# Kernel tuning notes

Hardware: AMD Instinct MI355X
Metric: run time of the kernel (lower is better)

Reference implementation:

```python
"""One inference step of a 2-layer hybrid decoder trunk with parallel head groups (Hymba-style).

Every layer: RMSNorm -> ONE combined input projection whose columns are partitioned among three
causal token mixers running side by side on the same normalised input:
  A  Conformer convolution module: GLU -> causal depthwise conv (width 31) -> LayerNorm over channels -> swish
  B  short gated convolution: B * conv_w3(C * x_in)
  C  chunked gMLP spatial gating: u * (W_s_masked @ LN(v) + b) inside 128-position chunks, per head
the three group outputs are concatenated and sent through ONE output projection, residual add;
then RMSNorm -> dense SwiGLU FFN -> residual add. One final RMSNorm.

Inputs:
  x_prompt      (BATCH, SEQ, D_MODEL)        new sequences, positions 0..SEQ-1
  x_sample      (DEC_BATCH, DEC_SEQ, D_MODEL) new tokens at positions PAST_LEN..PAST_LEN+DEC_SEQ-1
  state_conv_a  (DEPTH, DEC_BATCH, 30, C_A)   last 30 GLU rows feeding mixer A's depthwise conv
  state_conv_b  (DEPTH, DEC_BATCH, 2, C_B)    last 2 gated rows (C * x_in) feeding mixer B's conv
  weights (stacked over DEPTH where per-layer)
Outputs (tuple):
  y_prompt            (BATCH, SEQ, D_MODEL)
  y_sample            (DEC_BATCH, DEC_SEQ, D_MODEL)
  new_conv_a_prompt   (DEPTH, BATCH, 30, C_A)
  new_conv_b_prompt   (DEPTH, BATCH, 2, C_B)
  new_conv_a_sample   (DEPTH, DEC_BATCH, 30, C_A)
  new_conv_b_sample   (DEPTH, DEC_BATCH, 2, C_B)
  new_chunk_v_sample  (DEPTH, DEC_BATCH, DEC_SEQ, C_C)  normalised v rows of the new chunk (mixer C)
"""
import jax, jax.numpy as jnp
from jax import lax

D_MODEL = 1024
BATCH = 8
SEQ = 2048
DEPTH = 2
DEC_BATCH = 128
DEC_SEQ = 1

C_A = 3 * D_MODEL // 8
C_B = 3 * D_MODEL // 8
C_C = D_MODEL - C_A - C_B
N_HEADS_C = 4
HEAD_DIM_C = C_C // N_HEADS_C
D_MIX = C_A + C_B + C_C
K_A = 31
K_B = 3
CHUNK = 128
D_FF = -(-8 * D_MODEL // (3 * 256)) * 256
D_IN = 2 * C_A + 3 * C_B + 2 * C_C
EPS = 1e-6
SPLITS = (C_A, 2 * C_A, 2 * C_A + C_B, 2 * C_A + 2 * C_B, 2 * C_A + 3 * C_B, 2 * C_A + 3 * C_B + C_C)


def rmsnorm(x, g):
    xf = x.astype(jnp.float32)
    r = lax.rsqrt(jnp.mean(xf * xf, axis=-1, keepdims=True) + EPS)
    return (xf * r).astype(x.dtype) * g


def layernorm(x, g, b):
    xf = x.astype(jnp.float32)
    mu = jnp.mean(xf, axis=-1, keepdims=True)
    var = jnp.mean(jnp.square(xf - mu), axis=-1, keepdims=True)
    return ((xf - mu) * lax.rsqrt(var + EPS)).astype(x.dtype) * g + b


def causal_dwconv(xh, w):
    return lax.conv_general_dilated(
        xh, w[:, None, :].astype(xh.dtype), window_strides=(1,), padding='VALID',
        dimension_numbers=('NWC', 'WIO', 'NWC'), feature_group_count=xh.shape[-1])


def chunk_spatial(v, w_s, b_s):
    n, L, _ = v.shape
    n_chunks = -(-L // CHUNK)
    vp = jnp.pad(v, ((0, 0), (0, n_chunks * CHUNK - L), (0, 0)))
    vp = vp.reshape(n, n_chunks, CHUNK, N_HEADS_C, HEAD_DIM_C)
    mask = jnp.tril(jnp.ones((CHUNK, CHUNK), dtype=w_s.dtype))
    out = jnp.einsum('hts,ncshd->ncthd', w_s * mask, vp) + jnp.transpose(b_s)[None, None, :, :, None]
    return out.reshape(n, n_chunks * CHUNK, C_C)[:, :L]


def mixer(h, buf_a, buf_b, w_in, dw_a, dw_a_bias, ln_a_g, ln_a_b, conv_b_w, ln_c_g, ln_c_b, w_s, b_s, w_o):
    z = h @ w_in
    a_val, a_gate, b_x, b_b, b_c, c_u, c_v = jnp.split(z, SPLITS, axis=-1)
    hist_a = jnp.concatenate([buf_a, a_val * jax.nn.sigmoid(a_gate)], axis=1)
    ya = jax.nn.silu(layernorm(causal_dwconv(hist_a, dw_a) + dw_a_bias, ln_a_g, ln_a_b))
    hist_b = jnp.concatenate([buf_b, b_c * b_x], axis=1)
    yb = b_b * causal_dwconv(hist_b, conv_b_w)
    u = jax.nn.gelu(c_u)
    vn = layernorm(jax.nn.gelu(c_v), ln_c_g, ln_c_b)
    yc = u * chunk_spatial(vn, w_s, b_s)
    out = jnp.concatenate([ya, yb, yc], axis=-1) @ w_o
    return out, hist_a[:, -(K_A - 1):], hist_b[:, -(K_B - 1):], vn


def trunk(x, bufs_a, bufs_b, norm_mix_g, w_in, dw_a, dw_a_bias, ln_a_g, ln_a_b, conv_b_w,
          ln_c_g, ln_c_b, w_s, b_s, w_o, norm_ffn_g, w_ffn_in, w_ffn_out, norm_final_g):
    new_a, new_b, new_v = [], [], []
    for i in range(DEPTH):
        m, ba, bb, vn = mixer(rmsnorm(x, norm_mix_g[i]), bufs_a[i], bufs_b[i], w_in[i], dw_a[i],
                              dw_a_bias[i], ln_a_g[i], ln_a_b[i], conv_b_w[i], ln_c_g[i], ln_c_b[i],
                              w_s[i], b_s[i], w_o[i])
        x = x + m
        gate, up = jnp.split(rmsnorm(x, norm_ffn_g[i]) @ w_ffn_in[i], 2, axis=-1)
        x = x + (jax.nn.silu(gate) * up) @ w_ffn_out[i]
        new_a.append(ba)
        new_b.append(bb)
        new_v.append(vn)
    return rmsnorm(x, norm_final_g), new_a, new_b, new_v


def setup_inputs(seed: int = 0) -> dict:
    key = jax.random.key(seed)
    ks = jax.random.split(key, 24)
    f32 = jnp.float32
    nrm = lambda k, shape, s: jax.random.normal(k, shape, f32) * s
    return {
        "x_prompt": nrm(ks[0], (BATCH, SEQ, D_MODEL), 1.0),
        "x_sample": nrm(ks[1], (DEC_BATCH, DEC_SEQ, D_MODEL), 1.0),
        "state_conv_a": nrm(ks[2], (DEPTH, DEC_BATCH, K_A - 1, C_A), 0.5),
        "state_conv_b": nrm(ks[3], (DEPTH, DEC_BATCH, K_B - 1, C_B), 0.5),
        "norm_mix_g": 1.0 + nrm(ks[4], (DEPTH, D_MODEL), 0.02),
        "w_in": nrm(ks[5], (DEPTH, D_MODEL, D_IN), D_MODEL ** -0.5),
        "dw_a": nrm(ks[6], (DEPTH, K_A, C_A), K_A ** -0.5),
        "dw_a_bias": nrm(ks[7], (DEPTH, C_A), 0.02),
        "ln_a_g": 1.0 + nrm(ks[8], (DEPTH, C_A), 0.02),
        "ln_a_b": nrm(ks[9], (DEPTH, C_A), 0.02),
        "conv_b_w": nrm(ks[10], (DEPTH, K_B, C_B), K_B ** -0.5),
        "ln_c_g": 1.0 + nrm(ks[11], (DEPTH, C_C), 0.02),
        "ln_c_b": nrm(ks[12], (DEPTH, C_C), 0.02),
        "w_s": nrm(ks[13], (DEPTH, N_HEADS_C, CHUNK, CHUNK), 0.5 * CHUNK ** -0.5),
        "b_s": 1.0 + nrm(ks[14], (DEPTH, N_HEADS_C, CHUNK), 0.02),
        "w_o": nrm(ks[15], (DEPTH, D_MIX, D_MODEL), D_MIX ** -0.5),
        "norm_ffn_g": 1.0 + nrm(ks[16], (DEPTH, D_MODEL), 0.02),
        "w_ffn_in": nrm(ks[17], (DEPTH, D_MODEL, 2 * D_FF), D_MODEL ** -0.5),
        "w_ffn_out": nrm(ks[18], (DEPTH, D_FF, D_MODEL), D_FF ** -0.5),
        "norm_final_g": 1.0 + nrm(ks[19], (D_MODEL,), 0.02),
    }


def reference(x_prompt, x_sample, state_conv_a, state_conv_b, norm_mix_g, w_in, dw_a, dw_a_bias,
              ln_a_g, ln_a_b, conv_b_w, ln_c_g, ln_c_b, w_s, b_s, w_o, norm_ffn_g, w_ffn_in,
              w_ffn_out, norm_final_g):
    weights = (norm_mix_g, w_in, dw_a, dw_a_bias, ln_a_g, ln_a_b, conv_b_w, ln_c_g, ln_c_b,
               w_s, b_s, w_o, norm_ffn_g, w_ffn_in, w_ffn_out, norm_final_g)
    zeros_a = jnp.zeros((DEPTH, x_prompt.shape[0], K_A - 1, C_A), x_prompt.dtype)
    zeros_b = jnp.zeros((DEPTH, x_prompt.shape[0], K_B - 1, C_B), x_prompt.dtype)
    y_prompt, pa, pb, _ = trunk(x_prompt, zeros_a, zeros_b, *weights)
    y_sample, sa, sb, sv = trunk(x_sample, state_conv_a, state_conv_b, *weights)
    new_conv_a_prompt = jnp.stack(pa, axis=0)
    new_conv_b_prompt = jnp.stack(pb, axis=0)
    new_conv_a_sample = jnp.stack(sa, axis=0)
    new_conv_b_sample = jnp.stack(sb, axis=0)
    new_chunk_v_sample = jnp.stack(sv, axis=0)
    return (y_prompt, y_sample, new_conv_a_prompt, new_conv_b_prompt, new_conv_a_sample, new_conv_b_sample, new_chunk_v_sample)
```

## Files before the change

### kernel.hip

```cpp
#include <hip/hip_runtime.h>
#include <hip/hip_cooperative_groups.h>
#include <cstdio>
#include <cstdint>
namespace cg = cooperative_groups;
namespace pg8 {
#define PG8_LAS __attribute__((address_space(3)))
typedef unsigned short bf16_t;
typedef short bf16x8 __attribute__((ext_vector_type(8)));
typedef float f32x4 __attribute__((ext_vector_type(4)));
typedef unsigned u32x4 __attribute__((ext_vector_type(4)));
constexpr int BM = 256, BK = 64, HALF = 128, HTB = HALF * BK * 2  , STAGE_BYTES = 8 * HTB, NXCD = 8, WGM = 8;

__host__ __device__ __forceinline__ int lds_byte(int r, int c) { const int st = (r >> 4) * 2 + (c >> 5), rr = r & 15, cc = c & 31, ob = rr * 64 + cc * 2; return st * 1024 + (ob ^ (((ob >> 9) & 1) << 5)); }
__host__ __device__ __forceinline__ void stage_rc(int b, int& R, int& C) { const int st = b / 1024, sb = b % 1024, swz = sb ^ (((sb >> 9) & 1) << 5); R = (st >> 1) * 16 + swz / 64; C = (st & 1) * 32 + (swz % 64) / 2; }
__host__ __device__ __forceinline__ int perm32(int rho) { const int n = rho >> 4, i = rho & 15; return 8 * (i >> 2) + 4 * n + (i & 3); }

struct Unit { int pm, pn; };
struct Gemm { const bf16_t* A; const bf16_t* Bt; int M, N, K; };

struct StaticOrder {
    int nM, nN, nwg, G, c;
    __host__ __device__ void init(int M, int N, int G_, int c_) { nM = M / BM; nN = N / BM; nwg = nM * nN; G = G_; c = c_; }
    __host__ __device__ bool next(int i, Unit& u) const {
        const long L = (long)i * G + c; if (L >= nwg) return false;
// ... 91 lines not shown
            PG8_BAR; PG8_WAIT_L(0); PG8_MMA(0, 1, At, B1); PG8_BAR;
            PG8_LDA(At, 1, 1); PG8_STAGE(PG8_SA(1, 0), a3, voffA);
            PG8_BAR; PG8_WAIT_L(0); PG8_MMA(1, 0, At, B0); PG8_BAR; PG8_SCHED;
            PG8_STAGE(PG8_SB(1, 1), b3 + hstep, voffB);
            PG8_WAIT_V(6); PG8_BAR; PG8_MMA(1, 1, At, B1); PG8_BAR;
            }
        }
        if constexpr (ALIGN_EPI) { if (wr == 0) PG8_BAR; }
        if constexpr (!Epi::AFTER_DRAIN) { E(acc, cur, wr, wc, fr, fq); S.done(cur); }
        if (!has_next) break;
#pragma unroll
        for (int a = 0; a < 2; ++a)
#pragma unroll
            for (int b = 0; b < 2; ++b)
#pragma unroll
                for (int m = 0; m < 4; ++m)
#pragma unroll
                    for (int n = 0; n < 2; ++n) acc[a][b][m][n] = (f32x4){0.f, 0.f, 0.f, 0.f};
        cur = nxt; cA = nA; cB = nB; ++ui;
        if constexpr (ALIGN_EPI) { if (wr == 1) PG8_BAR; }
    }
    PG8_WAIT_V(0);
    if constexpr (!ALIGN_EPI) { if (wr == 0) PG8_BAR; }
    PG8_BAR;
    if constexpr (Epi::AFTER_DRAIN) { E.fused(acc, cur, wr, wc, fr, fq, lds, wid, lane); S.done(cur); }
#undef PG8_SA
#undef PG8_SB
#undef PG8_STAGE
#undef PG8_LDA
#undef PG8_LDB
#undef PG8_MMA
#undef PG8_WAIT_V
#undef PG8_WAIT_L
#undef PG8_BAR
#undef PG8_SCHED
}
}

namespace mk {
using pg8::bf16_t; using pg8::f32x4; using pg8::u32x4; using pg8::Unit; using pg8::cvt_pk_bf16;
#define LAS __attribute__((address_space(3)))
typedef unsigned u32x2 __attribute__((ext_vector_type(2)));
typedef float f32x2 __attribute__((ext_vector_type(2)));

constexpr int D = 1024, MP = 16384, MS = 128, MR = MP + MS, MT = 16640, SEQ = 2048, NSEQ = 8, DEPTH = 2;
constexpr int CA = 384, CB = 384, CC = 256, DIN = 2432, DINP = 2560, DFF = 2816, NFI = 5632, KA = 31;
constexpr int ZW = 1664, Z_GLU = 0, Z_GB = 384, Z_BB = 768, Z_U = 1152, Z_GV = 1408;
constexpr float EPS = 1e-6f;
constexpr int NWAVES = 8, NT = 512;
constexpr int LDS_BYTES = 147456;

constexpr size_t MiB = 1u << 20;
constexpr size_t WS_SSQ = 1 * MiB;
constexpr size_t WS_W = 2 * MiB, W_LAYER = 24 * MiB;
constexpr size_t WO_OFF = (size_t)DINP * D * 2, WFI_OFF = WO_OFF + (size_t)D * D * 2, WFO_OFF = WFI_OFF + (size_t)NFI * D * 2;
static_assert(WFO_OFF + (size_t)D * DFF * 2 <= W_LAYER, "weights fit");
constexpr size_t WS_XS0 = 50 * MiB;
constexpr size_t WS_XB = 51 * MiB;
constexpr size_t WS_X = 84 * MiB;
constexpr size_t WS_Z = 149 * MiB;
constexpr size_t WS_Y = 202 * MiB;
constexpr size_t WS_ACT = 149 * MiB;
constexpr size_t WS_END = 256 * MiB;
static_assert(WS_XB + (size_t)MT * D * 2 <= WS_X && WS_X + (size_t)MT * D * 4 <= WS_Z && WS_Z + (size_t)MT * ZW * 2 <= WS_Y && WS_Y + (size_t)MT * D * 2 <= WS_END && WS_ACT + (size_t)MT * DFF * 2 <= WS_END, "ws map");

constexpr size_t O_YP = 0, O_YS = O_YP + (size_t)MP * D, O_NCAP = O_YS + (size_t)MS * D, O_NCBP = O_NCAP + (size_t)DEPTH * NSEQ * 30 * CA,
                 O_NCAS = O_NCBP + (size_t)DEPTH * NSEQ * 2 * CB, O_NCBS = O_NCAS + (size_t)DEPTH * MS * 30 * CA, O_NCVS = O_NCBS + (size_t)DEPTH * MS * 2 * CB,
                 O_END = O_NCVS + (size_t)DEPTH * MS * CC;

__device__ __forceinline__ float frcp(float x) { return __builtin_amdgcn_rcpf(x); }
__device__ __forceinline__ float fexp(float x) { return __builtin_amdgcn_exp2f(x * 1.44269504089f); }
__device__ __forceinline__ float sigm(float x) { return frcp(1.f + fexp(-x)); }
__device__ __forceinline__ float silu(float x) { return x * sigm(x); }
__device__ __forceinline__ float gelu_t(float x) { const float t = 1.5957691216f * (x + 0.044715f * x * x * x); return x * sigm(t); }
__device__ __forceinline__ float frsq(float x) { return __builtin_amdgcn_rsqf(x); }
__device__ __forceinline__ float bflo(unsigned w) { return __uint_as_float(w << 16); }
__device__ __forceinline__ float bfhi(unsigned w) { return __uint_as_float(w & 0xffff0000u); }
__device__ __forceinline__ float bf1(bf16_t b) { return __uint_as_float((unsigned)b << 16); }
__device__ __forceinline__ float wave_sum(float v) {
#pragma unroll
    for (int o = 1; o < 64; o <<= 1) v += __shfl_xor(v, o);
    return v;
}

struct EpiIn {
    static constexpr bool PERM = true, AFTER_DRAIN = false;
    bf16_t* Z; const float* ssq;
    __device__ __forceinline__ void operator()(const f32x4 (&acc)[2][2][4][2], const Unit& u, int wr, int wc, int fr, int fq) const {
        const int row0 = u.pm * 256 + wr * 64 + fr, pn = u.pn, cl = wc * 32 + 8 * fq;
#pragma unroll
        for (int ai = 0; ai < 2; ++ai)
#pragma unroll
            for (int m = 0; m < 4; ++m) {
                const int row = row0 + ai * 128 + m * 16;
                const float rs = frsq(ssq[row] * (1.f / 1024.f) + EPS);
                bf16_t* zr = Z + (size_t)row * ZW;
                if (pn < 6) {
                    float v[8];
#pragma unroll
                    for (int n = 0; n < 2; ++n)
#pragma unroll
                        for (int i = 0; i < 4; ++i) { const float a = acc[ai][0][m][n][i] * rs, b = acc[ai][1][m][n][i] * rs; v[4 * n + i] = (pn < 3) ? a * sigm(b) : a * b; }
                    u32x4 w; w.x = cvt_pk_bf16(v[0], v[1]); w.y = cvt_pk_bf16(v[2], v[3]); w.z = cvt_pk_bf16(v[4], v[5]); w.w = cvt_pk_bf16(v[6], v[7]);
                    *(u32x4*)(zr + 128 * pn + cl) = w;
                } else {
#pragma unroll
// ... 113 lines not shown
    asm volatile("s_waitcnt vmcnt(0)" ::: "memory");
    __syncthreads();
    if (threadIdx.x == 0) {
        unsigned* bar = b.bar;
        __builtin_amdgcn_s_waitcnt(0);
        unsigned nloc = b.st[0], nx = b.st[1];
        if (nloc == 0u) { xcd_barrier_complete(bar, b.x, nloc, nx); b.st[0] = nloc; b.st[1] = nx; }
        const unsigned old = xb_add(&bar[XB_XSUB(b.x)], 1u);
        const unsigned gen = old / nloc;
        if (old + 1u == (gen + 1u) * nloc) {
            __builtin_amdgcn_fence(__ATOMIC_RELEASE, "agent");
            asm volatile("s_waitcnt vmcnt(0)" ::: "memory");
            const unsigned og = xb_add(&bar[XB_TOP], 1u);
            const unsigned tg = og / nx;
            if (og + 1u == (tg + 1u) * nx) xb_add(&bar[XB_TOPGEN], 1u);
            else XB_SPIN(xb_ld(&bar[XB_TOPGEN]) == tg, bar);
            __builtin_amdgcn_fence(__ATOMIC_ACQUIRE, "agent");
            xb_add(&bar[XB_XGEN(b.x)], 1u);
            asm volatile("s_waitcnt vmcnt(0)" ::: "memory");
        } else {
            XB_SPIN(xb_ld(&bar[XB_XGEN(b.x)]) == gen, bar);
            __builtin_amdgcn_fence(__ATOMIC_ACQUIRE, "agent");
            asm volatile("s_waitcnt vmcnt(0)" ::: "memory");
        }
    }
    __syncthreads();
}

__device__ __forceinline__ Fr relaunder(const Fr& F0) { Fr F = F0; int t = threadIdx.x; asm volatile("" : "+v"(t)); F.tid = t; F.lane = t & 63; F.wave = __builtin_amdgcn_readfirstlane(t >> 6); return F; }
__device__ __forceinline__ int map_row(int mode, int n) {
    if (mode == 0) return n;
    if (mode == 1) {
        if (n < 768) { const int half = n >= 384, j = n - 384 * half; return 256 * (j >> 7) + 128 * half + (j & 127); }
        if (n < 1152) { const int j = n - 768; return 768 + 256 * (j >> 7) + (j & 127); }
        if (n < 1536) return n + 384;
        if (n < 1920) { const int j = n - 1536; return 768 + 256 * (j >> 7) + 128 + (j & 127); }
        return n;
    }
    { const int half = n >= DFF, j = n - DFF * half; return 256 * (j >> 7) + 128 * half + (j & 127); }
}
__device__ __forceinline__ unsigned pk2(float lo, float hi) { return cvt_pk_bf16(lo, hi); }
__device__ __forceinline__ void p0_transpose_item(const float* W, int K, int N, bf16_t* WT, int mode, const float* g, LAS float* scr, int item, int lane) {
    const int nblk = N / 32, kb = item / nblk, nb = item % nblk, k0 = 64 * kb, n0 = 32 * nb;
#pragma unroll 8
    for (int i = 0; i < 32; ++i) { const int kk = 2 * i + (lane >> 5); float w = W[(size_t)(k0 + kk) * N + n0 + (lane & 31)]; if (g) w *= g[k0 + kk]; scr[kk * 33 + (lane & 31)] = w; }
    asm volatile("s_waitcnt lgkmcnt(0)" ::: "memory");
    const int c = lane & 7;
#pragma unroll
    for (int j = 0; j < 4; ++j) { const int n = (lane >> 3) + 8 * j; const LAS float* s = scr + (8 * c) * 33 + n;
        u32x4 o; o.x = pk2(s[0 * 33], s[1 * 33]); o.y = pk2(s[2 * 33], s[3 * 33]); o.z = pk2(s[4 * 33], s[5 * 33]); o.w = pk2(s[6 * 33], s[7 * 33]);
        *(u32x4*)(WT + (size_t)map_row(mode, n0 + n) * K + k0 + 8 * c) = o; }
    asm volatile("s_waitcnt lgkmcnt(0)" ::: "memory");
}
__device__ __forceinline__ void p0_prologue(const Fr& F0) {
    Fr F = relaunder(F0);
    KP a = kargs();
    LAS float* scr = (LAS float*)(F.lds + F.wave * 16384);
    const int gw = blockIdx.x * NWAVES + F.wave, NGW = F.G * NWAVES;
    constexpr int I_IN = (D / 64) * (DIN / 32), I_O = (D / 64) * (D / 32), I_FI = (D / 64) * (NFI / 32), I_FO = (DFF / 64) * (D / 32), I_L = I_IN + I_O + I_FI + I_FO;
    for (int it = gw; it < DEPTH * I_L; it += NGW) {
        const int l = it / I_L; int r = it % I_L;
        unsigned char* wl = a->ws + WS_W + (size_t)l * W_LAYER;
        if (r < I_IN) { p0_transpose_item(a->in[I_WIN] + (size_t)l * D * DIN, D, DIN, (bf16_t*)wl, 1, a->in[I_NMG] + l * D, scr, r, F.lane); continue; } r -= I_IN;
        if (r < I_O) { p0_transpose_item(a->in[I_WO] + (size_t)l * D * D, D, D, (bf16_t*)(wl + WO_OFF), 0, nullptr, scr, r, F.lane); continue; } r -= I_O;
        if (r < I_FI) { p0_transpose_item(a->in[I_WFI] + (size_t)l * D * NFI, D, NFI, (bf16_t*)(wl + WFI_OFF), 2, a->in[I_NFG] + l * D, scr, r, F.lane); continue; } r -= I_FI;
        p0_transpose_item(a->in[I_WFO] + (size_t)l * DFF * D, DFF, D, (bf16_t*)(wl + WFO_OFF), 0, nullptr, scr, r, F.lane);
    }
    for (int q = blockIdx.x * NT + F.tid; q < DEPTH * 16384; q += F.G * NT) { const int l = q >> 14, e = q & 16383;
        *(u32x4*)(a->ws + WS_W + (size_t)l * W_LAYER + (size_t)DIN * D * 2 + (size_t)e * 16) = (u32x4){0u, 0u, 0u, 0u}; }
    float* ssq = (float*)(a->ws + WS_SSQ); bf16_t* XB = (bf16_t*)(a->ws + WS_XB);
    for (int m = gw; m < MT; m += NGW) {
        f32x4 v[4]; float s = 0.f;
        if (m < MR) { const f32x4* xr = (const f32x4*)(m < MP ? a->in[I_XP] + (size_t)m * D : a->in[I_XS] + (size_t)(m - MP) * D) + F.lane;
#pragma unroll
            for (int j = 0; j < 4; ++j) { v[j] = xr[64 * j]; s += (v[j][0] * v[j][0] + v[j][1] * v[j][1]) + (v[j][2] * v[j][2] + v[j][3] * v[j][3]); }
        } else {
#pragma unroll
            for (int j = 0; j < 4; ++j) v[j] = (f32x4){0.f, 0.f, 0.f, 0.f};
        }
        s = wave_sum(s);
        u32x2* o8 = (u32x2*)(XB + (size_t)m * D) + F.lane;
#pragma unroll
        for (int j = 0; j < 4; ++j) { u32x2 w; w.x = pk2(v[j][0], v[j][1]); w.y = pk2(v[j][2], v[j][3]); o8[64 * j] = w; }
        if (F.lane == 0) ssq[m] = s;
    }
    for (int q = blockIdx.x * NT + F.tid; q < 4 * MT; q += F.G * NT) ssq[MT + q] = 0.f;
}

__device__ __forceinline__ void store_bf8(bf16_t* p, const float (&v)[8]) { u32x4 w; w.x = pk2(v[0], v[1]); w.y = pk2(v[2], v[3]); w.z = pk2(v[4], v[5]); w.w = pk2(v[6], v[7]); *(u32x4*)p = w; }
__device__ __forceinline__ void load_bf8(const bf16_t* p, float (&v)[8]) { const u32x4 w = *(const u32x4*)p; v[0] = bflo(w.x); v[1] = bfhi(w.x); v[2] = bflo(w.y); v[3] = bfhi(w.y); v[4] = bflo(w.z); v[5] = bfhi(w.z); v[6] = bflo(w.w); v[7] = bfhi(w.w); }

__device__ __forceinline__ void mix_ab_item(Fr& F, int l, int item) {
    KP a = kargs();
    const int b = item >> 6, blk = item & 63, t0 = blk * 32, rowbase = b * SEQ;
    const bf16_t* Z = (const bf16_t*)(a->ws + WS_Z); bf16_t* Y = (bf16_t*)(a->ws + WS_Y);
    LAS unsigned* G = (LAS unsigned*)F.lds;
    LAS float* CV = (LAS float*)(F.lds + 62 * 192 * 4);
    for (int q = F.tid; q < 62 * 48; q += NT) { const int r = q / 48, ch = q - r * 48, t = t0 - 30 + r;
        u32x4 val = (u32x4){0u, 0u, 0u, 0u};
        if (t >= 0) val = *(const u32x4*)(Z + (size_t)(rowbase + t) * ZW + Z_GLU + 8 * ch);
        *(LAS u32x4*)(G + r * 192 + 4 * ch) = val; }
    __syncthreads();
    if (F.tid < 384) {
        const int cp = F.tid % 192, half = F.tid / 192;
        float w0[KA], w1[KA];
        const float* dw = a->in[I_DWA] + (size_t)l * KA * CA + 2 * cp;
#pragma unroll
        for (int k = 0; k < KA; ++k) { const f32x2 wv = *(const f32x2*)(dw + k * CA); w0[k] = wv[0]; w1[k] = wv[1]; }
        const f32x2 bv = *(const f32x2*)(a->in[I_DWAB] + l * CA + 2 * cp);
        for (int rr = 0; rr < 16; ++rr) { const int row = half * 16 + rr; float a0 = bv[0], a1 = bv[1];
#pragma unroll
            for (int k = 0; k < KA; ++k) { const unsigned w = G[(row + k) * 192 + cp]; a0 += w0[k] * bflo(w); a1 += w1[k] * bfhi(w); }
            *(LAS f32x2*)(CV + row * CA + 2 * cp) = (f32x2){a0, a1}; }
    }
    for (int q = F.tid; q < 32 * 48; q += NT) { const int r = q / 48, ch = q - r * 48, t = t0 + r, c0 = 8 * ch;
        const bf16_t* zr = Z + (size_t)(rowbase + t) * ZW;
        float bb[8], g2[8], g1[8], g0[8], y[8];
        load_bf8(zr + Z_BB + c0, bb); load_bf8(zr + Z_GB + c0, g2);
        if (t >= 1) load_bf8(zr - ZW + Z_GB + c0, g1); else {
#pragma unroll
            for (int i = 0; i < 8; ++i) g1[i] = 0.f; }
        if (t >= 2) load_bf8(zr - 2 * ZW + Z_GB + c0, g0); else {
#pragma unroll
            for (int i = 0; i < 8; ++i) g0[i] = 0.f; }
        const float* cw = a->in[I_CBW] + (size_t)l * 3 * CB + c0;
#pragma unroll
        for (int i = 0; i < 8; ++i) y[i] = bb[i] * (cw[i] * g0[i] + cw[CB + i] * g1[i] + cw[2 * CB + i] * g2[i]);
        store_bf8(Y + (size_t)(rowbase + t) * D + CA + c0, y);
        if (t >= SEQ - 2) { float* o = a->out + O_NCBP + ((size_t)(l * NSEQ + b) * 2 + (t - (SEQ - 2))) * CB + c0;
#pragma unroll
            for (int i = 0; i < 8; ++i) o[i] = g2[i]; }
    }
    if (blk == 63) {
        for (int q = F.tid; q < 30 * 192; q += NT) { const int k = q / 192, cp = q - k * 192; const unsigned w = G[(32 + k) * 192 + cp];
            *(f32x2*)(a->out + O_NCAP + ((size_t)(l * NSEQ + b) * 30 + k) * CA + 2 * cp) = (f32x2){bflo(w), bfhi(w)}; }
    }
    __syncthreads();
    const float* lg = a->in[I_LAG] + l * CA; const float* lb = a->in[I_LAB] + l * CA;
#pragma unroll
    for (int i = 0; i < 4; ++i) { const int row = F.wave * 4 + i;
        f32x2 v[3]; float s = 0.f;
#pragma unroll
        for (int j = 0; j < 3; ++j) { v[j] = *(const LAS f32x2*)(CV + row * CA + 128 * j + 2 * F.lane); s += v[j][0] + v[j][1]; }
        const float mean = wave_sum(s) * (1.f / CA); float q = 0.f;
#pragma unroll
        for (int j = 0; j < 3; ++j) { v[j][0] -= mean; v[j][1] -= mean; q += v[j][0] * v[j][0] + v[j][1] * v[j][1]; }
        const float rstd = frsq(wave_sum(q) * (1.f / CA) + EPS);
        bf16_t* yr = Y + (size_t)(rowbase + t0 + row) * D;
#pragma unroll
        for (int j = 0; j < 3; ++j) { const int c = 128 * j + 2 * F.lane; const f32x2 gg = *(const f32x2*)(lg + c), bb = *(const f32x2*)(lb + c);
            *(unsigned*)(yr + c) = pk2(silu(v[j][0] * rstd * gg[0] + bb[0]), silu(v[j][1] * rstd * gg[1] + bb[1])); }
    }
    __syncthreads();
}

__device__ __forceinline__ void mix_c_item(Fr& F, int l, int item) {
    KP a = kargs();
    const int chunk = item >> 2, h = item & 3, row0 = chunk * 128;
    const bf16_t* Z = (const bf16_t*)(a->ws + WS_Z); bf16_t* Y = (bf16_t*)(a->ws + WS_Y);
    LAS float* Wl = (LAS float*)F.lds;
    LAS float* VN = (LAS float*)(F.lds + 128 * 132 * 4);
    const float* wsrc = a->in[I_WS] + (size_t)(l * 4 + h) * 128 * 128;
    for (int q = F.tid; q < 16384; q += NT) { const int t = q >> 7, s = q & 127; const float w = wsrc[q]; Wl[t * 132 + s] = (s <= t) ? w : 0.f; }
    {
        const float* lg = a->in[I_LCG] + l * CC + 4 * F.lane; const float* lb = a->in[I_LCB] + l * CC + 4 * F.lane;
        const f32x4 gg = *(const f32x4*)lg, bb = *(const f32x4*)lb;
        for (int i = 0; i < 16; ++i) { const int r = F.wave * 16 + i;
            const u32x2 w = *(const u32x2*)(Z + (size_t)(row0 + r) * ZW + Z_GV + 4 * F.lane);
            f32x4 v = (f32x4){bflo(w.x), bfhi(w.x), bflo(w.y), bfhi(w.y)};
            const float mean = wave_sum((v[0] + v[1]) + (v[2] + v[3])) * (1.f / CC);
            v = v - mean;
            const float rstd = frsq(wave_sum((v[0] * v[0] + v[1] * v[1]) + (v[2] * v[2] + v[3] * v[3])) * (1.f / CC) + EPS);
            if ((F.lane >> 4) == h) *(LAS f32x4*)(VN + r * 64 + 4 * (F.lane & 15)) = v * rstd * gg + bb;
        }
    }
    __syncthreads();
    const int tr = F.tid >> 4, tc = F.tid & 15;
    f32x4 acc[4];
#pragma unroll
    for (int i = 0; i < 4; ++i) acc[i] = (f32x4){0.f, 0.f, 0.f, 0.f};
    for (int s4 = 0; s4 < 32; ++s4) {
        f32x4 wv[4], vv[4];
#pragma unroll
        for (int i = 0; i < 4; ++i) wv[i] = *(const LAS f32x4*)(Wl + (4 * tr + i) * 132 + 4 * s4);
#pragma unroll
        for (int j = 0; j < 4; ++j) vv[j] = *(const LAS f32x4*)(VN + (4 * s4 + j) * 64 + 4 * tc);
#pragma unroll
        for (int i = 0; i < 4; ++i)
#pragma unroll
            for (int j = 0; j < 4; ++j) acc[i] += wv[i][j] * vv[j];
    }
    const float* bs = a->in[I_BS] + (size_t)(l * 4 + h) * 128;
#pragma unroll
    for (int i = 0; i < 4; ++i) { const int t = 4 * tr + i; const float bias = bs[t]; const size_t row = (size_t)(row0 + t);
        const u32x2 uw = *(const u32x2*)(Z + row * ZW + Z_U + 64 * h + 4 * tc);
        u32x2 o; o.x = pk2(bflo(uw.x) * (acc[i][0] + bias), bfhi(uw.x) * (acc[i][1] + bias)); o.y = pk2(bflo(uw.y) * (acc[i][2] + bias), bfhi(uw.y) * (acc[i][3] + bias));
        *(u32x2*)(Y + row * D + CA + CB + 64 * h + 4 * tc) = o; }
    __syncthreads();
}

__device__ __forceinline__ float block_sum(Fr& F, float v) {
    LAS float* red = (LAS float*)F.lds;
    v = wave_sum(v);
    if (F.lane == 0) red[F.wave] = v;
    __syncthreads();
    float s = 0.f;
#pragma unroll
    for (int i = 0; i < NWAVES; ++i) s += red[i];
    __syncthreads();
    return s;
}
__device__ __forceinline__ void mix_s_item(Fr& F, int l, int s) {
    KP a = kargs();
    const size_t row = (size_t)MP + s; const int c = F.tid;
    const bf16_t* zr = (const bf16_t*)(a->ws + WS_Z) + row * ZW; bf16_t* yr = (bf16_t*)(a->ws + WS_Y) + row * D;
    float conv = 0.f;
    if (c < CA) {
        const float glu = bf1(zr[Z_GLU + c]); const float* dw = a->in[I_DWA] + (size_t)l * KA * CA + c; const float* sa = a->in[I_SA] + ((size_t)(l * MS + s) * 30) * CA + c;
        float* oa = a->out + O_NCAS + ((size_t)(l * MS + s) * 30) * CA + c;
        conv = a->in[I_DWAB][l * CA + c] + dw[30 * CA] * glu;
        for (int k = 0; k < 30; ++k) { const float st = sa[k * CA]; conv += dw[k * CA] * st; if (k >= 1) oa[(k - 1) * CA] = st; }
        oa[29 * CA] = glu;
    }
    {
        const float mean = block_sum(F, c < CA ? conv : 0.f) * (1.f / CA); const float d = conv - mean;
        const float rstd = frsq(block_sum(F, c < CA ? d * d : 0.f) * (1.f / CA) + EPS);
        if (c < CA) yr[c] = (bf16_t)(pk2(silu(d * rstd * a->in[I_LAG][l * CA + c] + a->in[I_LAB][l * CA + c]), 0.f) & 0xffffu);
    }
    if (c < CB) {
        const float gb = bf1(zr[Z_GB + c]), bb = bf1(zr[Z_BB + c]); const float* sb = a->in[I_SB] + ((size_t)(l * MS + s) * 2) * CB + c; const float* cw = a->in[I_CBW] + (size_t)l * 3 * CB + c;
        const float s0 = sb[0], s1 = sb[CB];
        yr[CA + c] = (bf16_t)(pk2(bb * (cw[0] * s0 + cw[CB] * s1 + cw[2 * CB] * gb), 0.f) & 0xffffu);
        float* ob = a->out + O_NCBS + ((size_t)(l * MS + s) * 2) * CB + c; ob[0] = s1; ob[CB] = gb;
    }
    {
        const float gv = c < CC ? bf1(zr[Z_GV + c]) : 0.f;
        const float mean = block_sum(F, gv) * (1.f / CC); const float d = gv - mean;
        const float rstd = frsq(block_sum(F, c < CC ? d * d : 0.f) * (1.f / CC) + EPS);
        if (c < CC) { const float vn = d * rstd * a->in[I_LCG][l * CC + c] + a->in[I_LCB][l * CC + c];
            a->out[O_NCVS + (size_t)(l * MS + s) * CC + c] = vn;
            const int h = c >> 6; const float o = a->in[I_WS][(size_t)(l * 4 + h) * 128 * 128] * vn + a->in[I_BS][(size_t)(l * 4 + h) * 128];
            yr[CA + CB + c] = (bf16_t)(pk2(bf1(zr[Z_U + c]) * o, 0.f) & 0xffffu); }
    }
}
__device__ __forceinline__ void p2_mixers(const Fr& F0, int l) {
    Fr F = relaunder(F0);
    constexpr int N_C = 512, N_AB = 512, N_ALL = N_C + N_AB + MS;
    for (int it = blockIdx.x; it < N_ALL; it += F.G) {
#ifndef NO_C
        if (it < N_C) mix_c_item(F, l, it);
#endif
#ifndef NO_AB
        if (it >= N_C && it < N_C + N_AB) mix_ab_item(F, l, it - N_C);
#endif
#ifndef NO_S
        if (it >= N_C + N_AB) mix_s_item(F, l, it - N_C - N_AB);
#endif
    }
}

typedef short bf16x8s __attribute__((ext_vector_type(8)));
template <int KS, class SE>
__device__ __forceinline__ void sgemm_task(const Fr& F, const bf16_t* A, int lda, const bf16_t* Bt, int rb, int bt0, int bt1, const SE& epi) {
    constexpr int K = KS * 8;
    const int fr = F.lane & 15, fq = F.lane >> 4;
    const bf16_t* ap = A + (size_t)(rb * 16 + fr) * lda + F.wave * KS + fq * 8;
    const bf16_t* b0p = Bt + (size_t)(bt0 + fr) * K + F.wave * KS + fq * 8;
    const bf16_t* b1p = Bt + (size_t)(bt1 + fr) * K + F.wave * KS + fq * 8;
    f32x4 c0 = (f32x4){0.f, 0.f, 0.f, 0.f}, c1 = c0;
#pragma unroll
    for (int k = 0; k < KS; k += 32) {
        const bf16x8s av = *(const bf16x8s*)(ap + k), b0 = *(const bf16x8s*)(b0p + k), b1 = *(const bf16x8s*)(b1p + k);
        c0 = __builtin_amdgcn_mfma_f32_16x16x32_bf16(av, b0, c0, 0, 0, 0);
        c1 = __builtin_amdgcn_mfma_f32_16x16x32_bf16(av, b1, c1, 0, 0, 0);
    }
    LAS float* red = (LAS float*)F.lds;
#pragma unroll
    for (int i = 0; i < 4; ++i) { red[((F.wave * 2 + 0) * 16 + 4 * fq + i) * 16 + fr] = c0[i]; red[((F.wave * 2 + 1) * 16 + 4 * fq + i) * 16 + fr] = c1[i]; }
    __syncthreads();
    if (F.tid < 256) {
        float v0 = 0.f, v1 = 0.f;
#pragma unroll
        for (int w = 0; w < 8; ++w) { v0 += red[(w * 2 + 0) * 256 + F.tid]; v1 += red[(w * 2 + 1) * 256 + F.tid]; }
        epi(rb * 16 + (F.tid >> 4), F.tid & 15, v0, v1);
    }
    __syncthreads();
}
__device__ __forceinline__ bf16_t f2bf(float v) { return (bf16_t)(cvt_pk_bf16(v, 0.f) & 0xffffu); }
struct SEpiIn { bf16_t* Z; const float* ssq; int pn, ct;
    __device__ __forceinline__ void operator()(int srow, int c, float v0, float v1) const {
        const size_t row = (size_t)MP + srow; const float rs = frsq(ssq[row] * (1.f / 1024.f) + EPS); bf16_t* zr = Z + row * ZW;
        if (pn < 6) { const float x = v0 * rs, y = v1 * rs; zr[128 * pn + 16 * ct + c] = f2bf(pn < 3 ? x * sigm(y) : x * y); }
        else {
            const int col0 = Z_BB + 256 * (pn - 6) + 32 * ct + c, col1 = col0 + 16;
            if (col0 < ZW) zr[col0] = f2bf(col0 >= Z_U ? gelu_t(v0 * rs) : v0 * rs);
            if (col1 < ZW) zr[col1] = f2bf(col1 >= Z_U ? gelu_t(v1 * rs) : v1 * rs);
        }
    } };
struct SEpiFfn { bf16_t* ACT; const float* ssq; int pn, ct;
    __device__ __forceinline__ void operator()(int srow, int c, float v0, float v1) const {
        const size_t row = (size_t)MP + srow; const float rs = frsq(ssq[row] * (1.f / 1024.f) + EPS);
        ACT[row * DFF + 128 * pn + 16 * ct + c] = f2bf(silu(v0 * rs) * (v1 * rs));
    } };
struct SEpiRes { const float* resid  ; float* X; bf16_t* XB; float* ssq_out; int col;
    __device__ __forceinline__ void operator()(int srow, int c, float v0, float v1) const {
        const size_t row = (size_t)MP + srow; const float* rp = resid + (size_t)srow * D + col + c;
        const float x0 = rp[0] + v0, x1 = rp[16] + v1;
        X[row * D + col + c] = x0; X[row * D + col + 16 + c] = x1; XB[row * D + col + c] = f2bf(x0); XB[row * D + col + 16 + c] = f2bf(x1);
        float ss = x0 * x0 + x1 * x1;
        ss += __shfl_xor(ss, 1); ss += __shfl_xor(ss, 2); ss += __shfl_xor(ss, 4); ss += __shfl_xor(ss, 8);
        if (c == 0) __hip_atomic_fetch_add(ssq_out + row, ss, __ATOMIC_RELAXED, __HIP_MEMORY_SCOPE_AGENT);
    } };
#define SAMPLE_LOOP(U, NTASKS, ...) do { const int _ls = (U) % F.G, _nl = F.G - _ls; if ((int)blockIdx.x >= _ls) for (int t = (int)blockIdx.x - _ls; t < (NTASKS); t += _nl) { __VA_ARGS__ } } while (0)
__device__ __forceinline__ void p6_final(const Fr& F0) {
    Fr F = relaunder(F0);
    KP a = kargs();
    const int gw = blockIdx.x * NWAVES + F.wave, NGW = F.G * NWAVES;
    const float* X = (const float*)(a->ws + WS_X); const float* ssq = (const float*)(a->ws + WS_SSQ) + 4 * MT;
    const f32x4* gp = (const f32x4*)a->in[I_NFIN] + F.lane;
    f32x4 g[4];
#pragma unroll
    for (int j = 0; j < 4; ++j) g[j] = gp[64 * j];
    for (int m = gw; m < MR; m += NGW) {
        const float rs = frsq(ssq[m] * (1.f / 1024.f) + EPS);
        const f32x4* xr = (const f32x4*)(X + (size_t)m * D) + F.lane;
        f32x4* yo = (f32x4*)(m < MP ? a->out + O_YP + (size_t)m * D : a->out + O_YS + (size_t)(m - MP) * D) + F.lane;
#pragma unroll
        for (int j = 0; j < 4; ++j) yo[64 * j] = xr[64 * j] * rs * g[j];
    }
}

__global__ void __launch_bounds__(NT, 2) fwd_mega(Args args) {
    extern __shared__ __attribute__((aligned(16))) unsigned char lds[];
    cg::grid_group grid = cg::this_grid();
    Fr F;
    const Fr& F0 = F;
    F.lds = (LAS unsigned char*)lds; F.tid = threadIdx.x; F.lane = F.tid & 63; F.wave = __builtin_amdgcn_readfirstlane(F.tid >> 6); F.G = gridDim.x;
    if (args.ws == nullptr) grid.sync();
    volatile LAS unsigned* MISC = (volatile LAS unsigned*)(F.lds + 131072 + 320);
    if (F.tid < 32) MISC[F.tid] = 0u;
    __syncthreads();
// ... 119 lines not shown
```

Before: 1.314 ms.

## Use MFMA for gMLP spatial gating and restructure conformer conv work split

The masked spatial-gating weights are pre-converted once in the prologue into a causal-masked bf16 copy in workspace. Mixer C then computes W_s @ LN(v) with bf16 MFMA on a transposed LDS tile, covering two heads per work item, instead of an fp32 scalar outer-product loop. Mixer A/B items are doubled to 64 rows. Six waves run the depthwise conv from a register sliding window with packed FMAs, while the other two waves compute the short gated conv at the same time. This cuts the number of work items and the VALU cost, but lowers the precision of the spatial gating matmul to bf16 and adds DUP_* debug macros.

```diff
diff --git a/kernel.hip b/kernel.hip
--- a/kernel.hip
+++ b/kernel.hip
@@ -167,6 +167,7 @@
 
 constexpr size_t MiB = 1u << 20;
 constexpr size_t WS_SSQ = 1 * MiB;
+constexpr size_t WS_S = 256 * 1024;
 constexpr size_t WS_W = 2 * MiB, W_LAYER = 24 * MiB;
 constexpr size_t WO_OFF = (size_t)DINP * D * 2, WFI_OFF = WO_OFF + (size_t)D * D * 2, WFO_OFF = WFI_OFF + (size_t)NFI * D * 2;
 static_assert(WFO_OFF + (size_t)D * DFF * 2 <= W_LAYER, "weights fit");
@@ -386,6 +387,9 @@
         *(u32x4*)(WT + (size_t)map_row(mode, n0 + n) * K + k0 + 8 * c) = o; }
     asm volatile("s_waitcnt lgkmcnt(0)" ::: "memory");
 }
+__device__ __forceinline__ void store_bf8(bf16_t* p, const float (&v)[8]) { u32x4 w; w.x = pk2(v[0], v[1]); w.y = pk2(v[2], v[3]); w.z = pk2(v[4], v[5]); w.w = pk2(v[6], v[7]); *(u32x4*)p = w; }
+__device__ __forceinline__ void load_bf8(const bf16_t* p, float (&v)[8]) { const u32x4 w = *(const u32x4*)p; v[0] = bflo(w.x); v[1] = bfhi(w.x); v[2] = bflo(w.y); v[3] = bfhi(w.y); v[4] = bflo(w.z); v[5] = bfhi(w.z); v[6] = bflo(w.w); v[7] = bfhi(w.w); }
+
 __device__ __forceinline__ void p0_prologue(const Fr& F0) {
     Fr F = relaunder(F0);
     KP a = kargs();
@@ -419,117 +423,136 @@
         if (F.lane == 0) ssq[m] = s;
     }
     for (int q = blockIdx.x * NT + F.tid; q < 4 * MT; q += F.G * NT) ssq[MT + q] = 0.f;
-}
-
-__device__ __forceinline__ void store_bf8(bf16_t* p, const float (&v)[8]) { u32x4 w; w.x = pk2(v[0], v[1]); w.y = pk2(v[2], v[3]); w.z = pk2(v[4], v[5]); w.w = pk2(v[6], v[7]); *(u32x4*)p = w; }
-__device__ __forceinline__ void load_bf8(const bf16_t* p, float (&v)[8]) { const u32x4 w = *(const u32x4*)p; v[0] = bflo(w.x); v[1] = bfhi(w.x); v[2] = bflo(w.y); v[3] = bfhi(w.y); v[4] = bflo(w.z); v[5] = bfhi(w.z); v[6] = bflo(w.w); v[7] = bfhi(w.w); }
+    for (int q = blockIdx.x * NT + F.tid; q < DEPTH * 4 * 128 * 128 / 8; q += F.G * NT) { const int s0 = (8 * q) & 127, t = ((8 * q) >> 7) & 127;
+        const f32x4 wa = *(const f32x4*)(a->in[I_WS] + (size_t)8 * q), wb = *(const f32x4*)(a->in[I_WS] + (size_t)8 * q + 4);
+        float v[8];
+#pragma unroll
+        for (int i = 0; i < 4; ++i) { v[i] = (s0 + i <= t) ? wa[i] : 0.f; v[4 + i] = (s0 + 4 + i <= t) ? wb[i] : 0.f; }
+        store_bf8((bf16_t*)(a->ws + WS_S) + (size_t)8 * q, v); }
+}
 
 __device__ __forceinline__ void mix_ab_item(Fr& F, int l, int item) {
     KP a = kargs();
-    const int b = item >> 6, blk = item & 63, t0 = blk * 32, rowbase = b * SEQ;
+    const int b = item >> 5, blk = item & 31, t0 = blk * 64, rowbase = b * SEQ;
     const bf16_t* Z = (const bf16_t*)(a->ws + WS_Z); bf16_t* Y = (bf16_t*)(a->ws + WS_Y);
     LAS unsigned* G = (LAS unsigned*)F.lds;
-    LAS float* CV = (LAS float*)(F.lds + 62 * 192 * 4);
-    for (int q = F.tid; q < 62 * 48; q += NT) { const int r = q / 48, ch = q - r * 48, t = t0 - 30 + r;
+    LAS float* CV = (LAS float*)(F.lds + 94 * 192 * 4);
+    for (int q = F.tid; q < 94 * 48; q += NT) { const int r = q / 48, ch = q - r * 48, t = t0 - 30 + r;
         u32x4 val = (u32x4){0u, 0u, 0u, 0u};
         if (t >= 0) val = *(const u32x4*)(Z + (size_t)(rowbase + t) * ZW + Z_GLU + 8 * ch);
         *(LAS u32x4*)(G + r * 192 + 4 * ch) = val; }
     __syncthreads();
-    if (F.tid < 384) {
-        const int cp = F.tid % 192, half = F.tid / 192;
-        float w0[KA], w1[KA];
-        const float* dw = a->in[I_DWA] + (size_t)l * KA * CA + 2 * cp;
-#pragma unroll
-        for (int k = 0; k < KA; ++k) { const f32x2 wv = *(const f32x2*)(dw + k * CA); w0[k] = wv[0]; w1[k] = wv[1]; }
-        const f32x2 bv = *(const f32x2*)(a->in[I_DWAB] + l * CA + 2 * cp);
-        for (int rr = 0; rr < 16; ++rr) { const int row = half * 16 + rr; float a0 = bv[0], a1 = bv[1];
-#pragma unroll
-            for (int k = 0; k < KA; ++k) { const unsigned w = G[(row + k) * 192 + cp]; a0 += w0[k] * bflo(w); a1 += w1[k] * bfhi(w); }
-            *(LAS f32x2*)(CV + row * CA + 2 * cp) = (f32x2){a0, a1}; }
-    }
-    for (int q = F.tid; q < 32 * 48; q += NT) { const int r = q / 48, ch = q - r * 48, t = t0 + r, c0 = 8 * ch;
-        const bf16_t* zr = Z + (size_t)(rowbase + t) * ZW;
-        float bb[8], g2[8], g1[8], g0[8], y[8];
-        load_bf8(zr + Z_BB + c0, bb); load_bf8(zr + Z_GB + c0, g2);
-        if (t >= 1) load_bf8(zr - ZW + Z_GB + c0, g1); else {
-#pragma unroll
-            for (int i = 0; i < 8; ++i) g1[i] = 0.f; }
-        if (t >= 2) load_bf8(zr - 2 * ZW + Z_GB + c0, g0); else {
-#pragma unroll
-            for (int i = 0; i < 8; ++i) g0[i] = 0.f; }
-        const float* cw = a->in[I_CBW] + (size_t)l * 3 * CB + c0;
-#pragma unroll
-        for (int i = 0; i < 8; ++i) y[i] = bb[i] * (cw[i] * g0[i] + cw[CB + i] * g1[i] + cw[2 * CB + i] * g2[i]);
-        store_bf8(Y + (size_t)(rowbase + t) * D + CA + c0, y);
-        if (t >= SEQ - 2) { float* o = a->out + O_NCBP + ((size_t)(l * NSEQ + b) * 2 + (t - (SEQ - 2))) * CB + c0;
-#pragma unroll
-            for (int i = 0; i < 8; ++i) o[i] = g2[i]; }
-    }
-    if (blk == 63) {
-        for (int q = F.tid; q < 30 * 192; q += NT) { const int k = q / 192, cp = q - k * 192; const unsigned w = G[(32 + k) * 192 + cp];
+    const float* lg = a->in[I_LAG] + l * CA; const float* lb = a->in[I_LAB] + l * CA;
+#pragma unroll 1
+    for (int p = 0; p < 2; ++p) {
+        if (F.wave < 6) {
+            const int cp = F.tid % 192, half = F.tid / 192;
+            f32x2 wk[KA];
+            const float* dw = a->in[I_DWA] + (size_t)l * KA * CA + 2 * cp;
+#pragma unroll
+            for (int k = 0; k < KA; ++k) wk[k] = *(const f32x2*)(dw + k * CA);
+            const f32x2 bv = *(const f32x2*)(a->in[I_DWAB] + l * CA + 2 * cp);
+#pragma unroll 1
+            for (int g = 0; g < 2; ++g) { const int r0 = p * 32 + half * 16 + g * 8;
+                f32x2 xw[38];
+#pragma unroll
+                for (int j = 0; j < 38; ++j) { const unsigned w = G[(r0 + j) * 192 + cp]; xw[j] = (f32x2){bflo(w), bfhi(w)}; }
+#pragma unroll
+                for (int rr = 0; rr < 8; ++rr) { f32x2 acc = bv;
+#pragma unroll
+                    for (int k = 0; k < KA; ++k) acc = __builtin_elementwise_fma(wk[k], xw[rr + k], acc);
+                    *(LAS f32x2*)(CV + (r0 - p * 32 + rr) * CA + 2 * cp) = acc; }
+            }
+        } else {
+            for (int q = F.tid - 384; q < 32 * 48; q += 128) { const int r = q / 48, ch = q - r * 48, t = t0 + p * 32 + r, c0 = 8 * ch;
+                const bf16_t* zr = Z + (size_t)(rowbase + t) * ZW;
+                float bb[8], g2[8], g1[8], g0[8], y[8];
+                load_bf8(zr + Z_BB + c0, bb); load_bf8(zr + Z_GB + c0, g2);
+                if (t >= 1) load_bf8(zr - ZW + Z_GB + c0, g1); else {
+#pragma unroll
+                    for (int i = 0; i < 8; ++i) g1[i] = 0.f; }
+                if (t >= 2) load_bf8(zr - 2 * ZW + Z_GB + c0, g0); else {
+#pragma unroll
+                    for (int i = 0; i < 8; ++i) g0[i] = 0.f; }
+                const f32x4* cw = (const f32x4*)(a->in[I_CBW] + (size_t)l * 3 * CB + c0);
+                const f32x4 w0a = cw[0], w0b = cw[1], w1a = cw[CB / 4], w1b = cw[CB / 4 + 1], w2a = cw[2 * CB / 4], w2b = cw[2 * CB / 4 + 1];
+#pragma unroll
+                for (int i = 0; i < 4; ++i) { y[i] = bb[i] * (w0a[i] * g0[i] + w1a[i] * g1[i] + w2a[i] * g2[i]); y[4 + i] = bb[4 + i] * (w0b[i] * g0[4 + i] + w1b[i] * g1[4 + i] + w2b[i] * g2[4 + i]); }
+                store_bf8(Y + (size_t)(rowbase + t) * D + CA + c0, y);
+                if (t >= SEQ - 2) { float* o = a->out + O_NCBP + ((size_t)(l * NSEQ + b) * 2 + (t - (SEQ - 2))) * CB + c0;
+#pragma unroll
+                    for (int i = 0; i < 8; ++i) o[i] = g2[i]; }
+            }
+        }
+        __syncthreads();
+#pragma unroll
+        for (int i = 0; i < 4; ++i) { const int row = F.wave * 4 + i;
+            f32x2 v[3]; float sm = 0.f;
+#pragma unroll
+            for (int j = 0; j < 3; ++j) { v[j] = *(const LAS f32x2*)(CV + row * CA + 128 * j + 2 * F.lane); sm += v[j][0] + v[j][1]; }
+            const float mean = wave_sum(sm) * (1.f / CA); float q = 0.f;
+#pragma unroll
+            for (int j = 0; j < 3; ++j) { v[j][0] -= mean; v[j][1] -= mean; q += v[j][0] * v[j][0] + v[j][1] * v[j][1]; }
+            const float rstd = frsq(wave_sum(q) * (1.f / CA) + EPS);
+            bf16_t* yr = Y + (size_t)(rowbase + t0 + p * 32 + row) * D;
+#pragma unroll
+            for (int j = 0; j < 3; ++j) { const int c = 128 * j + 2 * F.lane; const f32x2 gg = *(const f32x2*)(lg + c), bb = *(const f32x2*)(lb + c);
+                *(unsigned*)(yr + c) = pk2(silu(v[j][0] * rstd * gg[0] + bb[0]), silu(v[j][1] * rstd * gg[1] + bb[1])); }
+        }
+        __syncthreads();
+    }
+    if (blk == 31) {
+        for (int q = F.tid; q < 30 * 192; q += NT) { const int k = q / 192, cp = q - k * 192; const unsigned w = G[(64 + k) * 192 + cp];
             *(f32x2*)(a->out + O_NCAP + ((size_t)(l * NSEQ + b) * 30 + k) * CA + 2 * cp) = (f32x2){bflo(w), bfhi(w)}; }
-    }
-    __syncthreads();
-    const float* lg = a->in[I_LAG] + l * CA; const float* lb = a->in[I_LAB] + l * CA;
-#pragma unroll
-    for (int i = 0; i < 4; ++i) { const int row = F.wave * 4 + i;
-        f32x2 v[3]; float s = 0.f;
-#pragma unroll
-        for (int j = 0; j < 3; ++j) { v[j] = *(const LAS f32x2*)(CV + row * CA + 128 * j + 2 * F.lane); s += v[j][0] + v[j][1]; }
-        const float mean = wave_sum(s) * (1.f / CA); float q = 0.f;
-#pragma unroll
-        for (int j = 0; j < 3; ++j) { v[j][0] -= mean; v[j][1] -= mean; q += v[j][0] * v[j][0] + v[j][1] * v[j][1]; }
-        const float rstd = frsq(wave_sum(q) * (1.f / CA) + EPS);
-        bf16_t* yr = Y + (size_t)(rowbase + t0 + row) * D;
-#pragma unroll
-        for (int j = 0; j < 3; ++j) { const int c = 128 * j + 2 * F.lane; const f32x2 gg = *(const f32x2*)(lg + c), bb = *(const f32x2*)(lb + c);
-            *(unsigned*)(yr + c) = pk2(silu(v[j][0] * rstd * gg[0] + bb[0]), silu(v[j][1] * rstd * gg[1] + bb[1])); }
-    }
-    __syncthreads();
-}
-
+        __syncthreads();
+    }
+}
+
+typedef short bf16x8s __attribute__((ext_vector_type(8)));
+__device__ __forceinline__ bf16_t f2bf(float v) { return (bf16_t)(cvt_pk_bf16(v, 0.f) & 0xffffu); }
 __device__ __forceinline__ void mix_c_item(Fr& F, int l, int item) {
     KP a = kargs();
-    const int chunk = item >> 2, h = item & 3, row0 = chunk * 128;
+    const int chunk = item >> 1, hp = item & 1, row0 = chunk * 128;
     const bf16_t* Z = (const bf16_t*)(a->ws + WS_Z); bf16_t* Y = (bf16_t*)(a->ws + WS_Y);
-    LAS float* Wl = (LAS float*)F.lds;
-    LAS float* VN = (LAS float*)(F.lds + 128 * 132 * 4);
-    const float* wsrc = a->in[I_WS] + (size_t)(l * 4 + h) * 128 * 128;
-    for (int q = F.tid; q < 16384; q += NT) { const int t = q >> 7, s = q & 127; const float w = wsrc[q]; Wl[t * 132 + s] = (s <= t) ? w : 0.f; }
+    LAS bf16_t* VT = (LAS bf16_t*)F.lds;
     {
-        const float* lg = a->in[I_LCG] + l * CC + 4 * F.lane; const float* lb = a->in[I_LCB] + l * CC + 4 * F.lane;
-        const f32x4 gg = *(const f32x4*)lg, bb = *(const f32x4*)lb;
+        const f32x4 gg = *(const f32x4*)(a->in[I_LCG] + l * CC + 4 * F.lane), bb = *(const f32x4*)(a->in[I_LCB] + l * CC + 4 * F.lane);
+        u32x2 w[16];
+#pragma unroll
+        for (int i = 0; i < 16; ++i) w[i] = *(const u32x2*)(Z + (size_t)(row0 + F.wave * 16 + i) * ZW + Z_GV + 4 * F.lane);
+#pragma unroll
         for (int i = 0; i < 16; ++i) { const int r = F.wave * 16 + i;
-            const u32x2 w = *(const u32x2*)(Z + (size_t)(row0 + r) * ZW + Z_GV + 4 * F.lane);
-            f32x4 v = (f32x4){bflo(w.x), bfhi(w.x), bflo(w.y), bfhi(w.y)};
+            f32x4 v = (f32x4){bflo(w[i].x), bfhi(w[i].x), bflo(w[i].y), bfhi(w[i].y)};
             const float mean = wave_sum((v[0] + v[1]) + (v[2] + v[3])) * (1.f / CC);
             v = v - mean;
             const float rstd = frsq(wave_sum((v[0] * v[0] + v[1] * v[1]) + (v[2] * v[2] + v[3] * v[3])) * (1.f / CC) + EPS);
-            if ((F.lane >> 4) == h) *(LAS f32x4*)(VN + r * 64 + 4 * (F.lane & 15)) = v * rstd * gg + bb;
-        }
-    }
-    __syncthreads();
-    const int tr = F.tid >> 4, tc = F.tid & 15;
-    f32x4 acc[4];
-#pragma unroll
-    for (int i = 0; i < 4; ++i) acc[i] = (f32x4){0.f, 0.f, 0.f, 0.f};
-    for (int s4 = 0; s4 < 32; ++s4) {
-        f32x4 wv[4], vv[4];
-#pragma unroll
-        for (int i = 0; i < 4; ++i) wv[i] = *(const LAS f32x4*)(Wl + (4 * tr + i) * 132 + 4 * s4);
-#pragma unroll
-        for (int j = 0; j < 4; ++j) vv[j] = *(const LAS f32x4*)(VN + (4 * s4 + j) * 64 + 4 * tc);
-#pragma unroll
-        for (int i = 0; i < 4; ++i)
-#pragma unroll
-            for (int j = 0; j < 4; ++j) acc[i] += wv[i][j] * vv[j];
-    }
-    const float* bs = a->in[I_BS] + (size_t)(l * 4 + h) * 128;
-#pragma unroll
-    for (int i = 0; i < 4; ++i) { const int t = 4 * tr + i; const float bias = bs[t]; const size_t row = (size_t)(row0 + t);
-        const u32x2 uw = *(const u32x2*)(Z + row * ZW + Z_U + 64 * h + 4 * tc);
-        u32x2 o; o.x = pk2(bflo(uw.x) * (acc[i][0] + bias), bfhi(uw.x) * (acc[i][1] + bias)); o.y = pk2(bflo(uw.y) * (acc[i][2] + bias), bfhi(uw.y) * (acc[i][3] + bias));
-        *(u32x2*)(Y + row * D + CA + CB + 64 * h + 4 * tc) = o; }
+            if ((F.lane >> 5) == hp) { const f32x4 o = v * rstd * gg + bb; const int d0 = 4 * (F.lane & 31);
+#pragma unroll
+                for (int j = 0; j < 4; ++j) VT[(d0 + j) * 136 + r] = f2bf(o[j]); }
+        }
+    }
+    __syncthreads();
+    const int fr = F.lane & 15, fq = F.lane >> 4, tw = F.wave * 16;
+    const bf16_t* WSm = (const bf16_t*)(a->ws + WS_S);
+#pragma unroll
+    for (int hh = 0; hh < 2; ++hh) { const int h = 2 * hp + hh;
+        const bf16_t* wrow = WSm + ((size_t)(l * 4 + h) * 128 + tw + fr) * 128 + 8 * fq;
+        bf16x8s af[4];
+#pragma unroll
+        for (int kk = 0; kk < 4; ++kk) af[kk] = *(const bf16x8s*)(wrow + 32 * kk);
+        f32x4 acc[4];
+#pragma unroll
+        for (int ct = 0; ct < 4; ++ct) { acc[ct] = (f32x4){0.f, 0.f, 0.f, 0.f};
+#pragma unroll
+            for (int kk = 0; kk < 4; ++kk) { const bf16x8s bf = *(const LAS bf16x8s*)(VT + (64 * hh + 16 * ct + fr) * 136 + 32 * kk + 8 * fq);
+                acc[ct] = __builtin_amdgcn_mfma_f32_16x16x32_bf16(af[kk], bf, acc[ct], 0, 0, 0); } }
+        const float* bs = a->in[I_BS] + (size_t)(l * 4 + h) * 128;
+#pragma unroll
+        for (int i = 0; i < 4; ++i) { const int t = tw + 4 * fq + i; const float bias = bs[t]; const size_t row = (size_t)(row0 + t);
+#pragma unroll
+            for (int ct = 0; ct < 4; ++ct) { const int d = 128 * hp + 64 * hh + 16 * ct + fr;
+                Y[row * D + CA + CB + d] = f2bf(bf1(Z[row * ZW + Z_U + d]) * (acc[ct][i] + bias)); } }
+    }
     __syncthreads();
 }
 
@@ -579,7 +602,7 @@
 }
 __device__ __forceinline__ void p2_mixers(const Fr& F0, int l) {
     Fr F = relaunder(F0);
-    constexpr int N_C = 512, N_AB = 512, N_ALL = N_C + N_AB + MS;
+    constexpr int N_C = 256, N_AB = 256, N_ALL = N_C + N_AB + MS;
     for (int it = blockIdx.x; it < N_ALL; it += F.G) {
 #ifndef NO_C
         if (it < N_C) mix_c_item(F, l, it);
@@ -590,10 +613,18 @@
 #ifndef NO_S
         if (it >= N_C + N_AB) mix_s_item(F, l, it - N_C - N_AB);
 #endif
-    }
-}
-
-typedef short bf16x8s __attribute__((ext_vector_type(8)));
+#ifdef DUP_C
+        if (it < N_C) mix_c_item(F, l, it);
+#endif
+#ifdef DUP_AB
+        if (it >= N_C && it < N_C + N_AB) mix_ab_item(F, l, it - N_C);
+#endif
+#ifdef DUP_S
+        if (it >= N_C + N_AB) mix_s_item(F, l, it - N_C - N_AB);
+#endif
+    }
+}
+
 template <int KS, class SE>
 __device__ __forceinline__ void sgemm_task(const Fr& F, const bf16_t* A, int lda, const bf16_t* Bt, int rb, int bt0, int bt1, const SE& epi) {
     constexpr int K = KS * 8;
@@ -620,7 +651,6 @@
     }
     __syncthreads();
 }
-__device__ __forceinline__ bf16_t f2bf(float v) { return (bf16_t)(cvt_pk_bf16(v, 0.f) & 0xffffu); }
 struct SEpiIn { bf16_t* Z; const float* ssq; int pn, ct;
     __device__ __forceinline__ void operator()(int srow, int c, float v0, float v1) const {
         const size_t row = (size_t)MP + srow; const float rs = frsq(ssq[row] * (1.f / 1024.f) + EPS); bf16_t* zr = Z + row * ZW;
```

After: 1.245 ms. 5.2% less time.
